# Optimization experiments

Measured on AMD Instinct MI355X. Metric: run time of the kernel, lower is better.

The kernel has to match this reference:

```python
import math
import jax, jax.numpy as jnp
from jax import lax

D_MODEL = 1024
BATCH = 2
SEQ = 16384
DEPTH = 2

N_A_LAYERS = DEPTH // 2
N_B_LAYERS = DEPTH - N_A_LAYERS
MEM_TOKENS = 256
D_FF = 2816
HEAD_DIM = 64
MEM_HEADS = 4
MEM_WIDTH = MEM_HEADS * HEAD_DIM
MLSTM_HEADS = 4
MLSTM_HEAD_DIM = 192
MLSTM_WIDTH = MLSTM_HEADS * MLSTM_HEAD_DIM
MLSTM_CHUNK = 128
CONV_WIDTH = 4
DILATED_GROUPS = ((128, 1), (512, 4), (2048, 16))
HEADS_PER_GROUP = 4
N_DIL_HEADS = HEADS_PER_GROUP * len(DILATED_GROUPS)
DIL_WIDTH = N_DIL_HEADS * HEAD_DIM
A_IN_WIDTH = 4 * MLSTM_WIDTH + 2 * MLSTM_HEADS + MEM_WIDTH
B_IN_WIDTH = DIL_WIDTH + MEM_WIDTH
NUM_BUCKETS = 32
MAX_DISTANCE = 2048
RMS_EPS = 1e-6
NEG_INF = -1e30
ATTN_SCALE = HEAD_DIM ** -0.5


def rms_norm(x, gain):
    xf = x.astype(jnp.float32)
    y = xf * lax.rsqrt(jnp.mean(xf * xf, axis=-1, keepdims=True) + RMS_EPS)
    return (y * gain.astype(jnp.float32)).astype(x.dtype)


def swiglu(h, w_gate, w_up, w_down):
    return (jax.nn.silu(h @ w_gate) * (h @ w_up)) @ w_down


def causal_conv(x, w):
    C = x.shape[-1]
    return lax.conv_general_dilated(x, w[:, None, :].astype(x.dtype), window_strides=(1,),
                                    padding=[(w.shape[0] - 1, 0)],
                                    dimension_numbers=('NWC', 'WIO', 'NWC'),
                                    feature_group_count=C)


def t5_causal_bucket(dist):
    max_exact = NUM_BUCKETS // 2
    d_f = jnp.maximum(dist, 1).astype(jnp.float32)
    large = max_exact + (jnp.log(d_f / max_exact) / math.log(MAX_DISTANCE / max_exact)
                         * (NUM_BUCKETS - max_exact)).astype(jnp.int32)
    large = jnp.minimum(large, NUM_BUCKETS - 1)
    return jnp.where(dist < max_exact, dist, large)


def mlstm_chunkwise(q, k, v, i_pre, f_pre):
    B, S, H, DK = q.shape
    DV = v.shape[-1]
    L = MLSTM_CHUNK
    NC = S // L
    f32 = jnp.float32

    def chunks(t):
        t = t.astype(f32).reshape(B, NC, L, H, *t.shape[3:])
        return jnp.moveaxis(t, 3, 2)

    qc = chunks(q)
    kc = chunks(k) * (DK ** -0.5)
    vc = chunks(v)
    ic = chunks(i_pre)
    logf = jax.nn.log_sigmoid(chunks(f_pre))
    b = jnp.cumsum(logf, axis=-1)
    b_last = b[..., -1]
    a = b_last[..., None] - b + ic

    def step(carry, xs):
        C, n, m = carry
        k_j, v_j, a_j, bl_j = xs
        m_new = jnp.maximum(bl_j + m, jnp.max(a_j, axis=-1))
        w = jnp.exp(a_j - m_new[..., None])
        decay = jnp.exp(bl_j + m - m_new)
        C_new = decay[..., None, None] * C + jnp.einsum('bhl,bhlk,bhlv->bhkv', w, k_j, v_j)
        n_new = decay[..., None] * n + jnp.einsum('bhl,bhlk->bhk', w, k_j)
        return (C_new, n_new, m_new), (C, n, m)

    init = (jnp.zeros((B, H, DK, DV), f32), jnp.zeros((B, H, DK), f32), jnp.zeros((B, H), f32))
    xs = (jnp.moveaxis(kc, 1, 0), jnp.moveaxis(vc, 1, 0), jnp.moveaxis(a, 1, 0), jnp.moveaxis(b_last, 1, 0))
    _, (C0, n0, m0) = lax.scan(step, init, xs)
    C0 = jnp.moveaxis(C0, 0, 1)
    n0 = jnp.moveaxis(n0, 0, 1)
    m0 = jnp.moveaxis(m0, 0, 1)

    causal = jnp.tril(jnp.ones((L, L), dtype=bool))
    Dlog = jnp.where(causal, b[..., :, None] - b[..., None, :] + ic[..., None, :], NEG_INF)
    g = b + m0[..., None]
    m_t = jnp.maximum(g, jnp.max(Dlog, axis=-1))
    W = jnp.exp(Dlog - m_t[..., None]) * jnp.einsum('bchtk,bchsk->bchts', qc, kc)
    inter = jnp.exp(g - m_t)
    num = jnp.einsum('bchts,bchsv->bchtv', W, vc) + inter[..., None] * jnp.einsum('bchtk,bchkv->bchtv', qc, C0)
    den = jnp.sum(W, axis=-1) + inter * jnp.einsum('bchtk,bchk->bcht', qc, n0)
    h = num / jnp.maximum(jnp.abs(den), jnp.exp(-m_t))[..., None]
    return jnp.moveaxis(h, 2, 3).reshape(B, S, H, DV)


def dilated_group_attention(q, k, v, bias_table, window, dilation):
    B, S, H, E = q.shape
    blk = window // dilation
    span = window
    Lp = -(-S // span) * span
    nb = Lp // span
    pad = ((0, 0), (0, Lp - S), (0, 0), (0, 0))

    def to_blocks(t):
        t = jnp.pad(t.astype(jnp.float32), pad).reshape(B, Lp // dilation, dilation, H, E)
        return jnp.transpose(t, (0, 2, 1, 3, 4)).reshape(B, dilation, nb, blk, H, E)

    qb = to_blocks(q)
    kb = to_blocks(k)
    vb = to_blocks(v)
    prev = lambda t: jnp.pad(t, ((0, 0), (0, 0), (1, 0), (0, 0), (0, 0), (0, 0)))[:, :, :-1]
    kk = jnp.concatenate([prev(kb), kb], axis=3)
    vv = jnp.concatenate([prev(vb), vb], axis=3)

    qi = jnp.arange(blk)[:, None]
    kj = jnp.arange(2 * blk)[None, :]
    m_off = qi + blk - kj
    band = (m_off >= 0) & (m_off <= blk)
    bucket = t5_causal_bucket(jnp.clip(m_off, 0, blk) * dilation)
    bias = jnp.transpose(bias_table.astype(jnp.float32)[bucket], (2, 0, 1))
    n_idx = jnp.arange(nb)[:, None, None]
    allowed = band[None] & ~((n_idx == 0) & (kj[None] < blk))

    s = jnp.einsum('brnqhe,brnkhe->brnhqk', qb, kk) * ATTN_SCALE + bias
    s = jnp.where(allowed[:, None], s, NEG_INF)
    mx = jnp.max(s, axis=-1, keepdims=True)
    p = jnp.exp(s - mx)
    den = jnp.sum(p, axis=-1)
    out = jnp.einsum('brnhqk,brnkhe->brnqhe', p, vv) / jnp.moveaxis(den, 3, 4)[..., None]
    lse = mx[..., 0] + jnp.log(den)

    out = jnp.transpose(out.reshape(B, dilation, Lp // dilation, H, E), (0, 2, 1, 3, 4)).reshape(B, Lp, H, E)[:, :S]
    lse = jnp.moveaxis(lse, 3, 4).reshape(B, dilation, Lp // dilation, H)
    lse = jnp.transpose(lse, (0, 2, 1, 3)).reshape(B, Lp, H)[:, :S]
    return out, lse


def memory_cross_attention(q_mem, mem_n, w_mem_kv, q_gain, k_gain):
    B, S, _ = q_mem.shape
    M = mem_n.shape[1]
    q = rms_norm(q_mem.reshape(B, S, MEM_HEADS, HEAD_DIM), q_gain)
    kv = mem_n @ w_mem_kv
    k = rms_norm(kv[..., :MEM_WIDTH].reshape(B, M, MEM_HEADS, HEAD_DIM), k_gain)
    v = kv[..., MEM_WIDTH:].reshape(B, M, MEM_HEADS, HEAD_DIM)
    s = jnp.einsum('bshe,bmhe->bhsm', q.astype(jnp.float32), k.astype(jnp.float32)) * ATTN_SCALE
    p = jax.nn.softmax(s, axis=-1)
    out = jnp.einsum('bhsm,bmhe->bshe', p, v.astype(jnp.float32))
    return out.reshape(B, S, MEM_WIDTH).astype(q_mem.dtype)


def mlstm_mixer(h, mem_n, w_in, conv_w, gate_bias, h_gain, w_out, w_mem_kv, mq_gain, mk_gain):
    B, S, _ = h.shape
    W = MLSTM_WIDTH
    p = h @ w_in
    qk = jax.nn.silu(causal_conv(p[..., :2 * W], conv_w))
    v = p[..., 2 * W:3 * W]
    o = p[..., 3 * W:4 * W]
    gates = p[..., 4 * W:4 * W + 2 * MLSTM_HEADS].astype(jnp.float32) + gate_bias.astype(jnp.float32)
    q_mem = p[..., 4 * W + 2 * MLSTM_HEADS:]
    heads = lambda t: t.reshape(B, S, MLSTM_HEADS, MLSTM_HEAD_DIM)
    cell = mlstm_chunkwise(heads(qk[..., :W]), heads(qk[..., W:]), heads(v),
                           gates[..., :MLSTM_HEADS], gates[..., MLSTM_HEADS:])
    cell = rms_norm(cell, h_gain).reshape(B, S, W)
    h_a = (jax.nn.sigmoid(o.astype(jnp.float32)) * cell).astype(h.dtype)
    h_m = memory_cross_attention(q_mem, mem_n, w_mem_kv, mq_gain, mk_gain)
    return jnp.concatenate([h_a, h_m], axis=-1) @ w_out


def dilated_mixer(h, mem_n, k_sh, v_sh, w_q, q_gain, w_out, rel_bias, w_mem_kv, mq_gain, mk_gain):
    B, S, _ = h.shape
    p = h @ w_q
    q_d = rms_norm(p[..., :DIL_WIDTH].reshape(B, S, len(DILATED_GROUPS), HEADS_PER_GROUP, HEAD_DIM), q_gain)
    outs, lses = [], []
    for g, (window, dilation) in enumerate(DILATED_GROUPS):
        table = rel_bias[:, g * HEADS_PER_GROUP:(g + 1) * HEADS_PER_GROUP]
        o_g, l_g = dilated_group_attention(q_d[:, :, g], k_sh[:, :, g], v_sh[:, :, g], table, window, dilation)
        outs.append(o_g)
        lses.append(l_g)
    outs = jnp.stack(outs, axis=2)
    alpha = jax.nn.softmax(jnp.stack(lses, axis=2), axis=2)
    h_d = (outs * alpha[..., None]).reshape(B, S, DIL_WIDTH).astype(h.dtype)
    h_m = memory_cross_attention(p[..., DIL_WIDTH:], mem_n, w_mem_kv, mq_gain, mk_gain)
    return jnp.concatenate([h_d, h_m], axis=-1) @ w_out


def setup_inputs(seed: int = 0) -> dict:
    key = jax.random.key(seed)
    ks = iter(jax.random.split(key, 40))
    nrm = lambda shape, scale: jax.random.normal(next(ks), shape, jnp.float32) * scale
    gain = lambda shape: 1.0 + nrm(shape, 0.02)
    D, F = D_MODEL, D_FF
    return {
        'x': nrm((BATCH, SEQ, D), 1.0),
        'mem': nrm((BATCH, MEM_TOKENS, D), 1.0),
        'ffn1_norm': gain((DEPTH, D)),
        'ffn1_w_gate': nrm((DEPTH, D, F), D ** -0.5),
        'ffn1_w_up': nrm((DEPTH, D, F), D ** -0.5),
        'ffn1_w_down': nrm((DEPTH, F, D), F ** -0.5),
        'ffn2_norm': gain((DEPTH, D)),
        'ffn2_w_gate': nrm((DEPTH, D, F), D ** -0.5),
        'ffn2_w_up': nrm((DEPTH, D, F), D ** -0.5),
        'ffn2_w_down': nrm((DEPTH, F, D), F ** -0.5),
        'mix_norm': gain((DEPTH, D)),
        'mem_norm': gain((DEPTH, D)),
        'w_mem_kv': nrm((DEPTH, D, 2 * MEM_WIDTH), D ** -0.5),
        'mem_q_norm': gain((DEPTH, HEAD_DIM)),
        'mem_k_norm': gain((DEPTH, HEAD_DIM)),
        'a_w_in': nrm((N_A_LAYERS, D, A_IN_WIDTH), D ** -0.5),
        'a_conv': nrm((N_A_LAYERS, CONV_WIDTH, 2 * MLSTM_WIDTH), CONV_WIDTH ** -0.5),
        'a_gate_bias': jnp.concatenate([nrm((N_A_LAYERS, MLSTM_HEADS), 0.1),
                                        3.0 + nrm((N_A_LAYERS, MLSTM_HEADS), 0.5)], axis=-1),
        'a_h_norm': gain((N_A_LAYERS, MLSTM_HEADS, MLSTM_HEAD_DIM)),
        'a_w_out': nrm((N_A_LAYERS, MLSTM_WIDTH + MEM_WIDTH, D), (MLSTM_WIDTH + MEM_WIDTH) ** -0.5),
        'b_w_q': nrm((N_B_LAYERS, D, B_IN_WIDTH), D ** -0.5),
        'b_q_norm': gain((N_B_LAYERS, HEAD_DIM)),
        'b_w_out': nrm((N_B_LAYERS, DIL_WIDTH + MEM_WIDTH, D), (DIL_WIDTH + MEM_WIDTH) ** -0.5),
        'kv_norm': gain((D,)),
        'w_kv': nrm((D, 2 * DIL_WIDTH), D ** -0.5),
        'kv_k_norm': gain((HEAD_DIM,)),
        'rel_bias': nrm((NUM_BUCKETS, N_DIL_HEADS), 0.3),
    }


def reference(x, mem, ffn1_norm, ffn1_w_gate, ffn1_w_up, ffn1_w_down,
              ffn2_norm, ffn2_w_gate, ffn2_w_up, ffn2_w_down,
              mix_norm, mem_norm, w_mem_kv, mem_q_norm, mem_k_norm,
              a_w_in, a_conv, a_gate_bias, a_h_norm, a_w_out,
              b_w_q, b_q_norm, b_w_out, kv_norm, w_kv, kv_k_norm, rel_bias):
    B, S, _ = x.shape
    n_groups = len(DILATED_GROUPS)
    k_sh = None
    v_sh = None
    for layer in range(DEPTH):
        x = x + 0.5 * swiglu(rms_norm(x, ffn1_norm[layer]), ffn1_w_gate[layer], ffn1_w_up[layer], ffn1_w_down[layer])
        h = rms_norm(x, mix_norm[layer])
        mem_n = rms_norm(mem, mem_norm[layer])
# ... rest of the reference not shown
```

## Files before the change

kernel.hip:

```cpp
#include <hip/hip_runtime.h>
#include <hip/hip_cooperative_groups.h>
#include <stdint.h>
#include <stdio.h>
namespace cg = cooperative_groups;

typedef unsigned short bf16_t;
typedef __attribute__((ext_vector_type(8))) short bf16x8;
typedef __attribute__((ext_vector_type(4))) float f32x4;
#define LAS __attribute__((address_space(3)))
#define VMWAIT() asm volatile("s_waitcnt vmcnt(0)" ::: "memory")

constexpr int kT = 32768, kS = 16384;
constexpr int NTHR = 512, NWAVE = 8;
constexpr float EPS = 1e-6f;

constexpr size_t GU_SZ = 5632ull * 1024, DN_SZ = 1024ull * 2816, KV_SZ = 1536ull * 1024, IN_SZ = 3584ull * 1024,
                 SQ_SZ = 1024ull * 1024, MKV_SZ = 512ull * 1024;
constexpr size_t W_GU0 = 0, W_GU1 = GU_SZ, W_GU2 = 2 * GU_SZ, W_KV = 3 * GU_SZ, W_GU3 = W_KV + KV_SZ,
                 W_DN0 = W_GU3 + GU_SZ, W_DN1 = W_DN0 + DN_SZ, W_DN2 = W_DN1 + DN_SZ, W_DN3 = W_DN2 + DN_SZ,
                 W_IN = W_DN3 + DN_SZ, W_AOUT = W_IN + IN_SZ, W_BQ = W_AOUT + SQ_SZ, W_BOUT = W_BQ + SQ_SZ,
                 W_MKV0 = W_BOUT + SQ_SZ, W_MKV1 = W_MKV0 + MKV_SZ, W_END = W_MKV1 + MKV_SZ;
constexpr size_t PSZ = (size_t)kT * 768 * 2;
constexpr size_t OFF_W = 0;
constexpr size_t OFF_XB = (W_END * 2 + 255) / 256 * 256;
// ... 179 lines not shown
struct Unit { int pm, pn; };
struct StaticOrder {
  int nM, nN, nwg, G, c;
  __device__ void init(int M, int N, int G_, int c_) { nM = M / G8_BM; nN = N / G8_BM; nwg = nM * nN; G = G_; c = c_; }
  __device__ bool next(int i, Unit& u) const {
    const long L = (long)i * G + c; if (L >= nwg) return false;
    int wgid = (int)L; { const int q = nwg / G8_NXCD, r = nwg % G8_NXCD, xcd = wgid % G8_NXCD, off = wgid / G8_NXCD; wgid = (xcd < r ? xcd * (q + 1) : r * (q + 1) + (xcd - r) * q) + off; }
    const int nig = G8_WGM * nN, gid = wgid / nig, fm = gid * G8_WGM, gsz = (nM - fm) < G8_WGM ? (nM - fm) : G8_WGM;
    u.pm = fm + ((wgid % nig) % gsz); u.pn = (wgid % nig) / gsz; return true;
  }
};

__device__ __forceinline__ float rstd_row(const float* ssq, size_t row) {
  const float4* q = (const float4*)(ssq + row * 16);
  float4 a = q[0], b = q[1], c = q[2], d = q[3];
  float s = ((a.x + a.y) + (a.z + a.w)) + ((b.x + b.y) + (b.z + b.w)) + ((c.x + c.y) + (c.z + c.w)) + ((d.x + d.y) + (d.z + d.w));
  return rsqrtf(s * (1.f / 1024.f) + EPS);
}
template <class Epi>
__device__ __forceinline__ void gemm8(const bf16_t* gA, const bf16_t* gBt, int M, int N, int K, const Epi& E, int coff = 0) {
  LAS unsigned char* lds = (LAS unsigned char*)smem;
  StaticOrder S; S.init(M, N, (int)gridDim.x, (int)((blockIdx.x + coff) % gridDim.x));
  const int tid = threadIdx.x, wid = __builtin_amdgcn_readfirstlane(tid >> 6), lane = tid & 63, wr = wid >> 2, wc = wid & 3, fr = lane & 15, fq = lane >> 4;
  const int nt = K / G8_BK;
  unsigned voffA[2], voffB[2];
#pragma unroll
  for (int i = 0; i < 2; ++i) { int R, C; stage_rc(tid * 16 + i * 8192, R, C); const int Rb = Epi::PERM ? ((R & ~31) + perm32(R & 31)) : R;
    voffA[i] = (unsigned)(R * K + C) * 2u; voffB[i] = (unsigned)(Rb * K + C) * 2u; }
  const size_t kstep = (size_t)(G8_BK * 2);
  const size_t hstep = (size_t)G8_HALF * K * 2;
  const size_t tstep = 2 * hstep;
  const unsigned ldsw = (unsigned)wid * 1024u;
  const int aoff = lds_byte(wr * 64 + fr, fq * 8), boff = lds_byte(wc * 32 + fr, fq * 8);
#define PG8_SA(b, h) (((b) * 2 + (h)) * G8_HTB)
#define PG8_SB(b, h) ((4 + (b) * 2 + (h)) * G8_HTB)
#define PG8_STAGE(bufoff, gbase, voff) do { _Pragma("unroll") for (int _i = 0; _i < 2; ++_i) \
    __builtin_amdgcn_global_load_lds((const unsigned*)((const char*)(gbase) + (voff)[_i]), (LAS unsigned*)(lds + (bufoff) + ldsw + _i * 8192), 16, 0, 0); } while (0)
#define PG8_LDA(dst, b, h) do { _Pragma("unroll") for (int m = 0; m < 4; ++m) _Pragma("unroll") for (int k = 0; k < 2; ++k) dst[m][k] = *(const LAS bf16x8*)(lds + PG8_SA(b, h) + aoff + m * 2048 + k * 1024); } while (0)
#define PG8_LDB(dst, b, h) do { _Pragma("unroll") for (int n = 0; n < 2; ++n) _Pragma("unroll") for (int k = 0; k < 2; ++k) dst[n][k] = *(const LAS bf16x8*)(lds + PG8_SB(b, h) + boff + n * 2048 + k * 1024); } while (0)
#define PG8_MMA(ai, bj, At, Bt) do { __builtin_amdgcn_s_setprio(1); _Pragma("unroll") for (int m = 0; m < 4; ++m) _Pragma("unroll") for (int n = 0; n < 2; ++n) _Pragma("unroll") for (int k = 0; k < 2; ++k) \
    acc[ai][bj][m][n] = __builtin_amdgcn_mfma_f32_16x16x32_bf16(Bt[n][k], At[m][k], acc[ai][bj][m][n], 0, 0, 0); __builtin_amdgcn_s_setprio(0); } while (0)
#define PG8_WAIT_V(n) asm volatile("s_waitcnt vmcnt(" #n ")" ::: "memory")
#define PG8_WAIT_L(n) asm volatile("s_waitcnt lgkmcnt(" #n ")" ::: "memory")
#define PG8_BAR __builtin_amdgcn_s_barrier()
#define PG8_SCHED __builtin_amdgcn_sched_barrier(0)
  Unit cur, nxt; int ui = 0;
  if (E.ssq != nullptr) {
    float* sRs = (float*)(smem + 132096);
    Unit uu;
    for (int i = 0; S.next(i, uu); ++i)
      if (tid < 256) sRs[i * 256 + tid] = rstd_row(E.ssq, (size_t)uu.pm * 256 + tid);
    __syncthreads();
  }
  if (!S.next(0, cur)) return;
  f32x4 acc[2][2][4][2];
#pragma unroll
  for (int a = 0; a < 2; ++a)
#pragma unroll
    for (int b = 0; b < 2; ++b)
#pragma unroll
      for (int m = 0; m < 4; ++m)
#pragma unroll
        for (int n = 0; n < 2; ++n) acc[a][b][m][n] = (f32x4){0.f, 0.f, 0.f, 0.f};
  bf16x8 At[4][2], B0[2][2], B1[2][2];
  const char* cA = (const char*)gA + (size_t)cur.pm * tstep; const char* cB = (const char*)gBt + (size_t)cur.pn * tstep;
  PG8_STAGE(PG8_SB(0, 0), cB, voffB); PG8_STAGE(PG8_SA(0, 0), cA, voffA); PG8_STAGE(PG8_SB(0, 1), cB + hstep, voffB); PG8_STAGE(PG8_SA(0, 1), cA + hstep, voffA);
  if (wr == 1) PG8_BAR;
  PG8_WAIT_V(4); PG8_BAR;
  PG8_STAGE(PG8_SB(1, 0), cB + kstep, voffB); PG8_STAGE(PG8_SA(1, 0), cA + kstep, voffA); PG8_STAGE(PG8_SB(1, 1), cB + hstep + kstep, voffB);
  PG8_WAIT_V(6); PG8_BAR;
  for (;;) {
    const bool has_next = S.next(ui + 1, nxt);
    const char* nA = has_next ? (const char*)gA + (size_t)nxt.pm * tstep : cA; const char* nB = has_next ? (const char*)gBt + (size_t)nxt.pn * tstep : cB;
    for (int t = 0; t < nt; t += 2) {
      const bool last = (t == nt - 2);
      const char* a1 = cA + (size_t)(t + 1) * kstep;
      const char* a2 = last ? nA : cA + (size_t)(t + 2) * kstep; const char* b2 = last ? nB : cB + (size_t)(t + 2) * kstep;
      const char* a3 = a2 + kstep; const char* b3 = b2 + kstep;
      PG8_LDB(B0, 0, 0); PG8_SCHED; PG8_LDA(At, 0, 0); PG8_STAGE(PG8_SA(1, 1), a1 + hstep, voffA);
      PG8_WAIT_L(8); PG8_BAR; PG8_WAIT_L(0); PG8_MMA(0, 0, At, B0); PG8_BAR; PG8_SCHED;
      PG8_LDB(B1, 0, 1); PG8_STAGE(PG8_SB(0, 0), b2, voffB);
      PG8_BAR; PG8_WAIT_L(0); PG8_MMA(0, 1, At, B1); PG8_BAR;
      PG8_LDA(At, 0, 1); PG8_STAGE(PG8_SA(0, 0), a2, voffA);
      PG8_BAR; PG8_WAIT_L(0); PG8_MMA(1, 0, At, B0); PG8_BAR; PG8_SCHED;
      PG8_STAGE(PG8_SB(0, 1), b2 + hstep, voffB);
      PG8_WAIT_V(6); PG8_BAR; PG8_MMA(1, 1, At, B1); PG8_BAR;
      PG8_LDB(B0, 1, 0); PG8_SCHED; PG8_LDA(At, 1, 0); PG8_STAGE(PG8_SA(0, 1), a2 + hstep, voffA);
      PG8_WAIT_L(8); PG8_BAR; PG8_WAIT_L(0); PG8_MMA(0, 0, At, B0); PG8_BAR; PG8_SCHED;
      PG8_LDB(B1, 1, 1); PG8_STAGE(PG8_SB(1, 0), b3, voffB);
      PG8_BAR; PG8_WAIT_L(0); PG8_MMA(0, 1, At, B1); PG8_BAR;
      PG8_LDA(At, 1, 1); PG8_STAGE(PG8_SA(1, 0), a3, voffA);
      PG8_BAR; PG8_WAIT_L(0); PG8_MMA(1, 0, At, B0); PG8_BAR; PG8_SCHED;
      PG8_STAGE(PG8_SB(1, 1), b3 + hstep, voffB);
      PG8_WAIT_V(6); PG8_BAR; PG8_MMA(1, 1, At, B1); PG8_BAR;
    }
    E(acc, cur, ui, wr, wc, fr, fq);
    if (!has_next) break;
#pragma unroll
    for (int a = 0; a < 2; ++a)
#pragma unroll
      for (int b = 0; b < 2; ++b)
#pragma unroll
        for (int m = 0; m < 4; ++m)
#pragma unroll
          for (int n = 0; n < 2; ++n) acc[a][b][m][n] = (f32x4){0.f, 0.f, 0.f, 0.f};
    cur = nxt; cA = nA; cB = nB; ++ui;
  }
  PG8_WAIT_V(0);
  if (wr == 0) PG8_BAR;
  PG8_BAR;
#undef PG8_SA
#undef PG8_SB
#undef PG8_STAGE
#undef PG8_LDA
#undef PG8_LDB
#undef PG8_MMA
#undef PG8_WAIT_V
#undef PG8_WAIT_L
#undef PG8_BAR
#undef PG8_SCHED
}

typedef f32x4 Acc8[2][2][4][2];
__device__ __forceinline__ float sumq4(float v) {
  v += __shfl_xor(v, 16); v += __shfl_xor(v, 32);
  return v;
}
__device__ __forceinline__ void rstd8(int ui, int wr, int fr, float (&rs)[2][4]) {
  const float* sRs = (const float*)(smem + 132096) + ui * 256 + wr * 64 + fr;
#pragma unroll
  for (int ai = 0; ai < 2; ++ai)
#pragma unroll
    for (int m = 0; m < 4; ++m) rs[ai][m] = sRs[ai * 128 + m * 16];
}
__device__ __forceinline__ uint4 pack8(f32x4 a, f32x4 b) {
  uint4 o; o.x = pack2(a[0], a[1]); o.y = pack2(a[2], a[3]); o.z = pack2(b[0], b[1]); o.w = pack2(b[2], b[3]); return o;
}
__device__ __forceinline__ void epi8_swiglu(const Acc8& acc, const Unit& u, int ui, int wr, int wc, int fr, int fq, const float* ssq, bf16_t* H) {
  float rs8[2][4];
  rstd8(ui, wr, fr, rs8);
#pragma unroll
  for (int ai = 0; ai < 2; ++ai)
#pragma unroll
    for (int m = 0; m < 4; ++m) {
      const size_t row = (size_t)u.pm * 256 + ai * 128 + wr * 64 + m * 16 + fr;
      const float rs = rs8[ai][m];
      f32x4 h0, h1;
#pragma unroll
      for (int jj = 0; jj < 4; ++jj) {
        float g0 = acc[ai][0][m][0][jj] * rs, u0 = acc[ai][1][m][0][jj] * rs, g1 = acc[ai][0][m][1][jj] * rs, u1 = acc[ai][1][m][1][jj] * rs;
        h0[jj] = g0 * __builtin_amdgcn_rcpf(1.f + __expf(-g0)) * u0;
        h1[jj] = g1 * __builtin_amdgcn_rcpf(1.f + __expf(-g1)) * u1;
      }
      { typedef unsigned u32x4_t __attribute__((ext_vector_type(4))); const uint4 hv = pack8(h0, h1); u32x4_t hv4 = {hv.x, hv.y, hv.z, hv.w};
        __builtin_nontemporal_store(hv4, (u32x4_t*)(H + row * 2816 + u.pn * 128 + wc * 32 + fq * 8)); }
    }
}
__device__ __forceinline__ void epi8_plain(const Acc8& acc, const Unit& u, int ui, int wr, int wc, int fr, int fq, const float* ssq, bf16_t* dst, int ld, int col0) {
  float rs8[2][4];
  rstd8(ui, wr, fr, rs8);
#pragma unroll
  for (int ai = 0; ai < 2; ++ai)
#pragma unroll
    for (int m = 0; m < 4; ++m) {
      const size_t row = (size_t)u.pm * 256 + ai * 128 + wr * 64 + m * 16 + fr;
      const float rs = rs8[ai][m];
#pragma unroll
      for (int bj = 0; bj < 2; ++bj)
        *(uint4*)(dst + row * ld + col0 + bj * 128 + wc * 32 + fq * 8) = pack8(acc[ai][bj][m][0] * rs, acc[ai][bj][m][1] * rs);
    }
}
__device__ __forceinline__ void epi8_headnorm(const Acc8& acc, const Unit& u, int ui, int wr, int wc, int fr, int fq, const float* ssq, const float* gain,
                                              float scale, bf16_t* dst, int ld, int colbase) {
  f32x4 gn[2][2];
#pragma unroll
  for (int bj = 0; bj < 2; ++bj)
#pragma unroll
    for (int n = 0; n < 2; ++n) gn[bj][n] = *(const f32x4*)(gain + bj * 32 + fq * 8 + n * 4) * scale;
  VMWAIT();
  float rs8[2][4];
  rstd8(ui, wr, fr, rs8);
#pragma unroll
  for (int ai = 0; ai < 2; ++ai)
#pragma unroll
    for (int m = 0; m < 4; ++m) {
      const size_t row = (size_t)u.pm * 256 + ai * 128 + wr * 64 + m * 16 + fr;
      const float rs = rs8[ai][m];
      float ss = 0.f;
#pragma unroll
      for (int bj = 0; bj < 2; ++bj)
#pragma unroll
        for (int n = 0; n < 2; ++n) {
          const f32x4 a = acc[ai][bj][m][n];
          ss += a[0] * a[0] + a[1] * a[1] + a[2] * a[2] + a[3] * a[3];
        }
      ss = sumq4(ss) * rs * rs;
      const float r2 = rsqrtf(ss * (1.f / 64.f) + EPS) * rs;
#pragma unroll
      for (int bj = 0; bj < 2; ++bj)
        *(uint4*)(dst + row * ld + colbase + wc * 64 + bj * 32 + fq * 8) = pack8(acc[ai][bj][m][0] * r2 * gn[bj][0], acc[ai][bj][m][1] * r2 * gn[bj][1]);
    }
}

struct Epi8Swiglu {
  static constexpr bool PERM = true;
  const float* ssq; bf16_t* H;
  __device__ __forceinline__ void operator()(const Acc8& acc, const Unit& u, int ui, int wr, int wc, int fr, int fq) const { epi8_swiglu(acc, u, ui, wr, wc, fr, fq, ssq, H); }
};
struct Epi8Resid {
  static constexpr bool PERM = false;
  static constexpr const float* ssq = nullptr;
  const float* xin; float* xout; bf16_t* xb; float* ssqo; float scale;
  __device__ __forceinline__ void operator()(const Acc8& acc, const Unit& u, int ui, int wr, int wc, int fr, int fq) const {
#pragma unroll
    for (int ai = 0; ai < 2; ++ai)
#pragma unroll
      for (int mh = 0; mh < 2; ++mh) {
        f32x4 xv[2][2][2];
#pragma unroll
        for (int m2 = 0; m2 < 2; ++m2)
#pragma unroll
          for (int bj = 0; bj < 2; ++bj)
#pragma unroll
            for (int n = 0; n < 2; ++n)
              xv[m2][bj][n] = *(const f32x4*)(xin + ((size_t)u.pm * 256 + ai * 128 + wr * 64 + (mh * 2 + m2) * 16 + fr) * 1024 + u.pn * 256 + bj * 128 + wc * 32 + n * 16 + fq * 4);
        VMWAIT();
#pragma unroll
        for (int m2 = 0; m2 < 2; ++m2) {
          const int m = mh * 2 + m2;
          const size_t row = (size_t)u.pm * 256 + ai * 128 + wr * 64 + m * 16 + fr;
          float ss = 0.f;
#pragma unroll
          for (int bj = 0; bj < 2; ++bj)
#pragma unroll
            for (int n = 0; n < 2; ++n) {
              const size_t idx = row * 1024 + u.pn * 256 + bj * 128 + wc * 32 + n * 16 + fq * 4;
              f32x4 v = xv[m2][bj][n] + acc[ai][bj][m][n] * scale;
              __builtin_nontemporal_store(v, (f32x4*)(xout + idx));
              if (xb != nullptr) { uint2 o; o.x = pack2(v[0], v[1]); o.y = pack2(v[2], v[3]); *(uint2*)(xb + idx) = o; }
              ss += v[0] * v[0] + v[1] * v[1] + v[2] * v[2] + v[3] * v[3];
            }
          ss = sumq4(ss);
          if (fq == 0 && xb != nullptr) ssqo[row * 16 + u.pn * 4 + wc] = ss;
        }
      }
  }
};
struct Epi8InProj {
  static constexpr bool PERM = true;
  const float* ssq; bf16_t* Pbase; bf16_t* Cat; float* G; const float* mq_gain; const float* gate_bias;
  __device__ __forceinline__ void operator()(const Acc8& acc, const Unit& u, int ui, int wr, int wc, int fr, int fq) const {
    if (u.pn < 12) {
      const int arr = u.pn / 3, c0 = (u.pn - arr * 3) * 256;
      epi8_plain(acc, u, ui, wr, wc, fr, fq, ssq, Pbase + (size_t)arr * kT * 768, 768, c0);
    } else if (u.pn == 12) {
      epi8_headnorm(acc, u, ui, wr, wc, fr, fq, ssq, mq_gain, 0.125f, Cat, 1024, 768);
    } else if (wc == 0) {
      float rs8[2][4];
      rstd8(ui, wr, fr, rs8);
      if (fq == 0) {
#pragma unroll
        for (int ai = 0; ai < 2; ++ai)
#pragma unroll
          for (int m = 0; m < 4; ++m) {
            const size_t row = (size_t)u.pm * 256 + ai * 128 + wr * 64 + m * 16 + fr;
            *(f32x4*)(G + row * 8) = acc[ai][0][m][0] * rs8[ai][m];
            *(f32x4*)(G + row * 8 + 4) = acc[ai][0][m][1] * rs8[ai][m];
          }
      }
    }
  }
};
struct Epi8KvFfn {
  static constexpr bool PERM = true;
  const float* ssq; bf16_t* H; bf16_t* Ksh; bf16_t* Vtmp; const float* kgain;
  __device__ __forceinline__ void operator()(const Acc8& acc, const Unit& u, int ui, int wr, int wc, int fr, int fq) const {
    if (u.pn < 22) epi8_swiglu(acc, u, ui, wr, wc, fr, fq, ssq, H);
    else if (u.pn < 25) epi8_headnorm(acc, u, ui, wr, wc, fr, fq, ssq, kgain, 1.f, Ksh, 768, (u.pn - 22) * 256);
    else epi8_plain(acc, u, ui, wr, wc, fr, fq, ssq, Vtmp, 768, (u.pn - 25) * 256);
  }
};
struct Epi8QProj {
  static constexpr bool PERM = true;
  const float* ssq; bf16_t* Cat; const float* qgain; const float* mqgain;
  __device__ __forceinline__ void operator()(const Acc8& acc, const Unit& u, int ui, int wr, int wc, int fr, int fq) const {
    epi8_headnorm(acc, u, ui, wr, wc, fr, fq, ssq, (u.pn < 3) ? qgain : mqgain, 0.125f, Cat, 1024, u.pn * 256);
  }
};
struct Epi8MemKv {
  static constexpr bool PERM = true;
  const float* ssq; bf16_t* Kmem; bf16_t* Vtok; const float* kgain;
  __device__ __forceinline__ void operator()(const Acc8& acc, const Unit& u, int ui, int wr, int wc, int fr, int fq) const {
    if (u.pn == 0) epi8_headnorm(acc, u, ui, wr, wc, fr, fq, ssq, kgain, 1.f, Kmem, 256, 0);
    else epi8_plain(acc, u, ui, wr, wc, fr, fq, ssq, Vtok, 256, 0);
  }
};
__device__ __forceinline__ void memv_transpose(const bf16_t* Vtok, bf16_t* VmT) {
  for (int i = blockIdx.x * NTHR + threadIdx.x; i < 2 * 512 * 256; i += gridDim.x * NTHR) {
    const int mm = i & 255, e = (i >> 8) & 255, lb = i >> 16;
    VmT[i] = Vtok[((size_t)lb * 256 + mm) * 256 + e];
  }
}

__device__ __forceinline__ void phase_vtranspose(const bf16_t* Vtmp, bf16_t* VshT) {
  bf16_t* sT = (bf16_t*)smem;
  const int tid = threadIdx.x;
  for (int item = blockIdx.x; item < 256 * 12; item += gridDim.x) {
    const int head = item % 12, tt = item / 12, tokbase = tt * 128, b = tokbase / kS, pos0 = tokbase - b * kS;
    const int g = head >> 2, d = 1 << (2 * g);
    __syncthreads();
    for (int it = tid; it < 128 * 8; it += NTHR) {
      const int t = it >> 3, e8 = (it & 7) * 8;
      uint4 v = *(const uint4*)(Vtmp + (size_t)(tokbase + t) * 768 + head * 64 + e8);
      sT[(e8 + 0) * 136 + t] = (bf16_t)(v.x & 0xffff); sT[(e8 + 1) * 136 + t] = (bf16_t)(v.x >> 16);
      sT[(e8 + 2) * 136 + t] = (bf16_t)(v.y & 0xffff); sT[(e8 + 3) * 136 + t] = (bf16_t)(v.y >> 16);
      sT[(e8 + 4) * 136 + t] = (bf16_t)(v.z & 0xffff); sT[(e8 + 5) * 136 + t] = (bf16_t)(v.z >> 16);
      sT[(e8 + 6) * 136 + t] = (bf16_t)(v.w & 0xffff); sT[(e8 + 7) * 136 + t] = (bf16_t)(v.w >> 16);
    }
    __syncthreads();
    for (int pc = tid; pc < 64 * 16; pc += NTHR) {
      const int e = pc >> 4, piece = pc & 15;
      const int rr = (g == 0) ? 0 : (g == 1) ? (piece >> 2) : piece;
      const int s8 = (g == 0) ? piece : (g == 1) ? (piece & 3) : 0;
      const bf16_t* src = sT + e * 136 + rr;
      uint4 o;
      o.x = (uint32_t)src[(s8 * 8 + 0) * d] | ((uint32_t)src[(s8 * 8 + 1) * d] << 16);
      o.y = (uint32_t)src[(s8 * 8 + 2) * d] | ((uint32_t)src[(s8 * 8 + 3) * d] << 16);
      o.z = (uint32_t)src[(s8 * 8 + 4) * d] | ((uint32_t)src[(s8 * 8 + 5) * d] << 16);
      o.w = (uint32_t)src[(s8 * 8 + 6) * d] | ((uint32_t)src[(s8 * 8 + 7) * d] << 16);
      *(uint4*)(VshT + ((size_t)(b * 12 + head) * 64 + e) * kS + rr * (kS / d) + pos0 / d + s8 * 8) = o;
    }
  }
}

__device__ __forceinline__ bf16x8 u4_to_frag(uint4 v) { return __builtin_bit_cast(bf16x8, v); }
__device__ __forceinline__ uint4 mul_bf16x8(uint4 a, uint4 b) {
  uint4 o;
  o.x = pack2(bflo(a.x) * bflo(b.x), bfhi(a.x) * bfhi(b.x));
  o.y = pack2(bflo(a.y) * bflo(b.y), bfhi(a.y) * bfhi(b.y));
  o.z = pack2(bflo(a.z) * bflo(b.z), bfhi(a.z) * bfhi(b.z));
  o.w = pack2(bflo(a.w) * bflo(b.w), bfhi(a.w) * bfhi(b.w));
  return o;
}

__device__ __forceinline__ void phase_prep(const Params& P) {
  const bf16_t* Pk = (const bf16_t*)(P.ws + OFF_R1) + (size_t)kT * 768;
  const bf16_t* Pv = Pk + (size_t)kT * 768;
  bf16_t* kc = (bf16_t*)(P.ws + OFF_XB);
  bf16_t* kTt = (bf16_t*)(P.ws + OFF_R2);
  bf16_t* VT = kTt + (size_t)kT * 768;
  const float* G = (const float*)(P.ws + OFF_G);
  float* uArr = (float*)(P.ws + OFF_U);
  float* bArr = (float*)(P.ws + OFF_BC);
  bf16_t* eW = (bf16_t*)(P.ws + OFF_EW);
  float* umaxA = (float*)(P.ws + OFF_UMAX);
  float* blA = (float*)(P.ws + OFF_BL);
  bf16_t* sX = (bf16_t*)smem;
  float* sF = (float*)(smem + 51200);
  const int tid = threadIdx.x;
  const float kscale = 0.07216878364870322f;
  for (int item = blockIdx.x; item < 1024; item += gridDim.x) {
    const int bh = item >> 7, c = item & 127, b = bh >> 2, h = bh & 3;
    const size_t tok0 = (size_t)b * kS + (size_t)c * 128;
    __syncthreads();
    float ig = 0.f;
    if (tid < 128) {
      ig = G[(tok0 + tid) * 8 + h] + P.a_gate_bias[h];
      float fg = G[(tok0 + tid) * 8 + 4 + h] + P.a_gate_bias[4 + h];
      sF[tid] = fminf(fg, 0.f) - log1pf(__expf(-fabsf(fg)));
    }
    __syncthreads();
    float bt = 0.f;
    if (tid < 128) for (int s2 = 0; s2 <= tid; ++s2) bt += sF[s2];
    const float ut = ig - bt;
    __syncthreads();
    if (tid < 128) sF[tid] = ut;
    __syncthreads();
    float um = -3.0e38f;
    for (int s2 = 0; s2 < 128; ++s2) um = fmaxf(um, sF[s2]);
    if (tid < 128) {
      uArr[(size_t)item * 128 + tid] = ut;
      bArr[(size_t)item * 128 + tid] = bt;
      eW[(size_t)item * 128 + tid] = f2bf(__expf(ut - um));
      if (tid == 127) blA[item] = bt;
      if (tid == 0) umaxA[item] = um;
    }
    for (int it = tid; it < 128 * 24; it += NTHR) {
      const int t = it / 24, ch = (it - t * 24) * 8;
      const int spos = c * 128 + t;
      const bf16_t* src = Pk + (tok0 + t) * 768 + h * 192 + ch;
      uint4 xv[4];
// ... 54 lines not shown
  const float* umaxA = (const float*)(P.ws + OFF_UMAX);
  const float* blA = (const float*)(P.ws + OFF_BL);
  float* m0A = (float*)(P.ws + OFF_M0);
  bf16_t* C0T = (bf16_t*)(P.ws + OFF_R1) + (size_t)kT * 768;
  const int lane = threadIdx.x & 63, wid = threadIdx.x >> 6, nw = gridDim.x * NWAVE;
  const int r = lane & 15, q = lane >> 4;
  for (int unit = wid * gridDim.x + blockIdx.x; unit < 416; unit += nw) {
    const int bh = unit / 52, rem = unit - bh * 52, mv = rem >> 2, nk = rem & 3;
    const bf16_t* vt_base = VT + ((size_t)bh * 128 * 192 + (mv < 12 ? mv : 0) * 16 + r) * 128 + q * 8;
    const bf16_t* kt_base = kTt + ((size_t)bh * 128 * 192 + nk * 48 + r) * 128 + q * 8;
    const bf16_t* ew_base = eW + (size_t)bh * 128 * 128 + q * 8;
    bf16_t* c0_base = C0T + ((size_t)bh * 128 * 208 + mv * 16 + q * 4) * 192 + nk * 48 + r;
    f32x4 acc[3];
#pragma unroll
    for (int n = 0; n < 3; ++n) acc[n] = (f32x4){0.f, 0.f, 0.f, 0.f};
    float m = 0.f;
    uint4 A[4], B[3][4], E[4];
    float bl, um;
#define SCAN_LOAD(A_, B_, E_, bl_, um_, cc)                                                            \
  do {                                                                                                 \
    _Pragma("unroll") for (int ks = 0; ks < 4; ++ks) {                                                 \
      A_[ks] = *(const uint4*)(vt_base + (size_t)(cc) * 192 * 128 + ks * 32);                          \
      E_[ks] = *(const uint4*)(ew_base + (size_t)(cc) * 128 + ks * 32);                                \
      _Pragma("unroll") for (int n = 0; n < 3; ++n)                                                    \
        B_[n][ks] = *(const uint4*)(kt_base + (size_t)(cc) * 192 * 128 + (size_t)n * 16 * 128 + ks * 32); \
    }                                                                                                  \
    bl_ = blA[bh * 128 + (cc)]; um_ = umaxA[bh * 128 + (cc)];                                          \
  } while (0)
    SCAN_LOAD(A, B, E, bl, um, 0);
    VMWAIT();
    for (int c = 0; c < 128; ++c) {
#pragma unroll
      for (int n = 0; n < 3; ++n)
#pragma unroll
        for (int j = 0; j < 4; ++j) c0_base[(size_t)c * 208 * 192 + j * 192 + n * 16] = f2bf(acc[n][j]);
      if (rem == 0 && lane == 0) m0A[bh * 128 + c] = m;
      uint4 nA[4], nB[3][4], nE[4];
      float nbl = 0.f, num = 0.f;
      const int cn = (c + 1 < 128) ? c + 1 : c;
      SCAN_LOAD(nA, nB, nE, nbl, num, cn);
      const float mn = fmaxf(bl + m, bl + um);
      const float decay = __expf(bl + m - mn), sc = __expf(um + bl - mn);
      m = mn;
      f32x4 U[3];
#pragma unroll
      for (int n = 0; n < 3; ++n) U[n] = (f32x4){0.f, 0.f, 0.f, 0.f};
#pragma unroll
      for (int ks = 0; ks < 4; ++ks) {
        uint4 af;
        if (mv < 12) af = mul_bf16x8(A[ks], E[ks]);
        else af = (r == 0) ? E[ks] : make_uint4(0u, 0u, 0u, 0u);
#pragma unroll
        for (int n = 0; n < 3; ++n)
          U[n] = __builtin_amdgcn_mfma_f32_16x16x32_bf16(u4_to_frag(af), u4_to_frag(B[n][ks]), U[n], 0, 0, 0);
      }
#pragma unroll
      for (int n = 0; n < 3; ++n)
#pragma unroll
        for (int j = 0; j < 4; ++j) acc[n][j] = acc[n][j] * decay + sc * U[n][j];
      VMWAIT();
#pragma unroll
      for (int ks = 0; ks < 4; ++ks) {
        A[ks] = nA[ks]; E[ks] = nE[ks];
#pragma unroll
        for (int n = 0; n < 3; ++n) B[n][ks] = nB[n][ks];
      }
      bl = nbl; um = num;
    }
#undef SCAN_LOAD
  }
}

__device__ __forceinline__ void phase_chunk(const Params& P) {
  const bf16_t* Pq = (const bf16_t*)(P.ws + OFF_R1);
  const bf16_t* Po = Pq + (size_t)3 * kT * 768;
  const bf16_t* C0T = Pq + (size_t)kT * 768;
  const bf16_t* kc = (const bf16_t*)(P.ws + OFF_XB);
  const bf16_t* VT = (const bf16_t*)(P.ws + OFF_R2) + (size_t)kT * 768;
  const float* uArr = (const float*)(P.ws + OFF_U);
  const float* bArr = (const float*)(P.ws + OFF_BC);
  const float* m0A = (const float*)(P.ws + OFF_M0);
  bf16_t* Cat = (bf16_t*)(P.ws + OFF_CAT);
  bf16_t* sQ = (bf16_t*)smem;
  float* sU = (float*)(smem + 51200);
  float* sMx = (float*)(smem + 51712);
  float* sBt = (float*)(smem + 52224);
  float* sCw = (float*)(smem + 52736);
  const int tid = threadIdx.x, lane = tid & 63, wid = tid >> 6, r = lane & 15, q = lane >> 4;
  bf16_t* sWw = (bf16_t*)(smem + 55808) + wid * (16 * 136);
  for (int item = blockIdx.x; item < 1024; item += gridDim.x) {
    const int bh = item >> 7, c = item & 127, b = bh >> 2, h = bh & 3;
    const size_t tok0 = (size_t)b * kS + (size_t)c * 128;
    __syncthreads();
    for (int i = tid; i < 768; i += NTHR) { int j = i / 192, ch = i - j * 192; sCw[i] = P.a_conv[j * 1536 + h * 192 + ch]; }
    if (tid < 128) { sU[tid] = uArr[(size_t)item * 128 + tid]; sBt[tid] = bArr[(size_t)item * 128 + tid]; }
    const float m0 = m0A[item];
    __syncthreads();
    if (tid < 128) {
      float mx = m0;
      for (int s2 = 0; s2 <= tid; ++s2) mx = fmaxf(mx, sU[s2]);
      sMx[tid] = mx;
    }
    for (int it = tid; it < 128 * 24; it += NTHR) {
      const int t = it / 24, ch = (it - t * 24) * 8;
      const int spos = c * 128 + t;
      const bf16_t* src = Pq + (tok0 + t) * 768 + h * 192 + ch;
      float a[8] = {0.f, 0.f, 0.f, 0.f, 0.f, 0.f, 0.f, 0.f};
#pragma unroll
      for (int j = 0; j < 4; ++j) {
        uint4 xv = make_uint4(0u, 0u, 0u, 0u);
        if (spos - 3 + j >= 0) xv = *(const uint4*)(src - (ptrdiff_t)(3 - j) * 768);
        const float* w = sCw + j * 192 + ch;
        a[0] += w[0] * bflo(xv.x); a[1] += w[1] * bfhi(xv.x); a[2] += w[2] * bflo(xv.y); a[3] += w[3] * bfhi(xv.y);
        a[4] += w[4] * bflo(xv.z); a[5] += w[5] * bfhi(xv.z); a[6] += w[6] * bflo(xv.w); a[7] += w[7] * bfhi(xv.w);
      }
#pragma unroll
      for (int e = 0; e < 8; ++e) a[e] = a[e] / (1.f + __expf(-a[e]));
      uint4 o; o.x = pack2(a[0], a[1]); o.y = pack2(a[2], a[3]); o.z = pack2(a[4], a[5]); o.w = pack2(a[6], a[7]);
      *(uint4*)(sQ + t * 200 + ch) = o;
    }
    __syncthreads();
    {
      const int t0 = wid * 16, nmax = t0 >> 4, ks2max = (t0 + 15) >> 5;
      {
        bf16x8 Qf[6];
#pragma unroll
        for (int ks = 0; ks < 6; ++ks) Qf[ks] = *(const bf16x8*)(sQ + (t0 + r) * 200 + ks * 32 + q * 8);
        float mxr[4];
#pragma unroll
        for (int j = 0; j < 4; ++j) mxr[j] = sMx[t0 + q * 4 + j];
#pragma unroll
        for (int n = 0; n < 8; ++n) {
          f32x4 sa = (f32x4){0.f, 0.f, 0.f, 0.f};
          if (n <= nmax) {
            uint4 Kf[6];
#pragma unroll
            for (int ks = 0; ks < 6; ++ks) Kf[ks] = *(const uint4*)(kc + (tok0 + n * 16 + r) * 768 + h * 192 + ks * 32 + q * 8);
#pragma unroll
            for (int ks = 0; ks < 6; ++ks) sa = __builtin_amdgcn_mfma_f32_16x16x32_bf16(Qf[ks], u4_to_frag(Kf[ks]), sa, 0, 0, 0);
          }
          const int scol = n * 16 + r;
          const float us = sU[scol];
#pragma unroll
          for (int j = 0; j < 4; ++j) {
            const int trow = t0 + q * 4 + j;
            float w = (n <= nmax && scol <= trow) ? __expf(us - mxr[j]) * sa[j] : 0.f;
            sWw[(q * 4 + j) * 136 + scol] = f2bf(w);
          }
        }
      }
      f32x4 acc[13];
#pragma unroll
      for (int nv = 0; nv < 13; ++nv) acc[nv] = (f32x4){0.f, 0.f, 0.f, 0.f};
#pragma unroll 1
      for (int ks = 0; ks < 6; ++ks) {
        const bf16x8 qf = *(const bf16x8*)(sQ + (t0 + r) * 200 + ks * 32 + q * 8);
        uint4 Bf[13];
#pragma unroll
        for (int nv = 0; nv < 13; ++nv) Bf[nv] = *(const uint4*)(C0T + ((size_t)item * 208 + nv * 16 + r) * 192 + ks * 32 + q * 8);
#pragma unroll
        for (int nv = 0; nv < 13; ++nv) acc[nv] = __builtin_amdgcn_mfma_f32_16x16x32_bf16(qf, u4_to_frag(Bf[nv]), acc[nv], 0, 0, 0);
      }
#pragma unroll
      for (int j = 0; j < 4; ++j) {
        const float inter = __expf(m0 - sMx[t0 + q * 4 + j]);
#pragma unroll
        for (int nv = 0; nv < 13; ++nv) acc[nv][j] *= inter;
      }
#pragma unroll 1
      for (int ks2 = 0; ks2 <= ks2max; ++ks2) {
        const bf16x8 wf = *(const bf16x8*)(sWw + r * 136 + ks2 * 32 + q * 8);
        uint4 Bf[12];
#pragma unroll
        for (int nv = 0; nv < 12; ++nv) Bf[nv] = *(const uint4*)(VT + ((size_t)item * 192 + nv * 16 + r) * 128 + ks2 * 32 + q * 8);
#pragma unroll
        for (int nv = 0; nv < 12; ++nv) acc[nv] = __builtin_amdgcn_mfma_f32_16x16x32_bf16(wf, u4_to_frag(Bf[nv]), acc[nv], 0, 0, 0);
        const uint32_t one2 = (r == 0) ? 0x3F803F80u : 0u;
        acc[12] = __builtin_amdgcn_mfma_f32_16x16x32_bf16(wf, u4_to_frag(make_uint4(one2, one2, one2, one2)), acc[12], 0, 0, 0);
      }
      float hg[12];
#pragma unroll
      for (int nv = 0; nv < 12; ++nv) hg[nv] = P.a_h_norm[h * 192 + nv * 16 + r];
#pragma unroll 1
      for (int j = 0; j < 4; ++j) {
        const int trow = t0 + q * 4 + j;
        const size_t tok = tok0 + trow;
        float og[12];
#pragma unroll
        for (int nv = 0; nv < 12; ++nv) og[nv] = bf2f(Po[tok * 768 + h * 192 + nv * 16 + r]);
        float accj[13];
#pragma unroll
        for (int nv = 0; nv < 13; ++nv) accj[nv] = (j == 0) ? acc[nv][0] : (j == 1) ? acc[nv][1] : (j == 2) ? acc[nv][2] : acc[nv][3];
        const float den = __shfl(accj[12], lane & 48);
        const float mt = sBt[trow] + sMx[trow];
        const float inv = 1.f / fmaxf(fabsf(den), __expf(-mt));
        float ss = 0.f;
#pragma unroll
        for (int nv = 0; nv < 12; ++nv) { accj[nv] *= inv; ss += accj[nv] * accj[nv]; }
        ss = sum16(ss);
        const float rstd = rsqrtf(ss * (1.f / 192.f) + EPS);
        VMWAIT();
#pragma unroll
        for (int nv = 0; nv < 12; ++nv)
          Cat[tok * 1024 + h * 192 + nv * 16 + r] = f2bf(accj[nv] * rstd * hg[nv] * sigmoidf_(og[nv]));
      }
    }
  }
}

__device__ __forceinline__ float t5_bias(const float* rel_bias, int dist, int head) {
  int bucket;
  if (dist < 16) bucket = dist;
  else {
    int large = 16 + (int)(logf((float)dist / 16.f) / 4.852030263919617f * 16.f);
    bucket = large < 31 ? large : 31;
  }
  return rel_bias[bucket * 12 + head];
}

__device__ __forceinline__ void memattn_mfma(const Params& P, int layer, int gw, int nw) {
  bf16_t* Cat = (bf16_t*)(P.ws + OFF_CAT);
  const bf16_t* Kmem = (const bf16_t*)(P.ws + OFF_KMEM) + (size_t)layer * 512 * 256;
  const bf16_t* VmT = (const bf16_t*)(P.ws + OFF_VMEM) + (size_t)layer * 512 * 256;
  const int lane = threadIdx.x & 63, wid = threadIdx.x >> 6, r = lane & 15, q = lane >> 4;
  bf16_t* sP = (bf16_t*)smem + wid * (16 * 264);
  if (gw < 0) return;
  for (int item = gw; item < (kT / 16) * 4; item += nw) {
    const int head = item & 3;
    const size_t tok0 = (size_t)(item >> 2) * 16;
    const int b = (int)(tok0 / kS);
    bf16_t* qbase = Cat + tok0 * 1024 + 768 + head * 64;
    const uint4 qf0 = *(const uint4*)(qbase + (size_t)r * 1024 + q * 8);
    const uint4 qf1 = *(const uint4*)(qbase + (size_t)r * 1024 + 32 + q * 8);
    const bf16_t* Kb = Kmem + (size_t)b * 256 * 256 + head * 64 + q * 8;
    f32x4 sa[16];
#pragma unroll
    for (int n = 0; n < 16; ++n) {
      const uint4 k0 = *(const uint4*)(Kb + (size_t)(n * 16 + r) * 256);
      const uint4 k1 = *(const uint4*)(Kb + (size_t)(n * 16 + r) * 256 + 32);
      sa[n] = __builtin_amdgcn_mfma_f32_16x16x32_bf16(u4_to_frag(qf0), u4_to_frag(k0), (f32x4){0.f, 0.f, 0.f, 0.f}, 0, 0, 0);
      sa[n] = __builtin_amdgcn_mfma_f32_16x16x32_bf16(u4_to_frag(qf1), u4_to_frag(k1), sa[n], 0, 0, 0);
      if ((n & 3) == 3) __builtin_amdgcn_sched_barrier(0);
    }
    float inv[4];
#pragma unroll
    for (int j = 0; j < 4; ++j) {
      float mx = sa[0][j];
#pragma unroll
      for (int n = 1; n < 16; ++n) mx = fmaxf(mx, sa[n][j]);
      mx = max16(mx);
      float sum = 0.f;
#pragma unroll
      for (int n = 0; n < 16; ++n) {
        float p = __expf(sa[n][j] - mx);
        sum += p;
        sP[(q * 4 + j) * 264 + n * 16 + r] = f2bf(p);
      }
      inv[j] = 1.f / sum16(sum);
    }
    f32x4 o[4];
#pragma unroll
    for (int ne = 0; ne < 4; ++ne) o[ne] = (f32x4){0.f, 0.f, 0.f, 0.f};
    const bf16_t* Vb = VmT + (size_t)(b * 4 + head) * 64 * 256 + q * 8;
#pragma unroll
    for (int ks = 0; ks < 8; ++ks) {
      const bf16x8 pf = *(const bf16x8*)(sP + r * 264 + ks * 32 + q * 8);
#pragma unroll
      for (int ne = 0; ne < 4; ++ne) {
        const uint4 vf = *(const uint4*)(Vb + (size_t)(ne * 16 + r) * 256 + ks * 32);
        o[ne] = __builtin_amdgcn_mfma_f32_16x16x32_bf16(pf, u4_to_frag(vf), o[ne], 0, 0, 0);
      }
      if (ks & 1) __builtin_amdgcn_sched_barrier(0);
    }
    VMWAIT();
#pragma unroll
    for (int ne = 0; ne < 4; ++ne)
#pragma unroll
      for (int j = 0; j < 4; ++j) qbase[(size_t)(q * 4 + j) * 1024 + ne * 16 + r] = f2bf(o[ne][j] * inv[j]);
  }
}

__device__ __forceinline__ void dilated_slab(const Params& P, int pass, int sidx, int b, int p0, int hg, const float* sBias,
                                             float* sLse, bf16_t* sP) {
  bf16_t* Cat = (bf16_t*)(P.ws + OFF_CAT);
  const bf16_t* Ksh = (const bf16_t*)(P.ws + OFF_R2);
  const bf16_t* VshT = Ksh + (size_t)kT * 768;
  const int lane = threadIdx.x & 63, r = lane & 15, q = lane >> 4;
  const int g = sidx >> 4, i = sidx & 15, d = 1 << (2 * g), head = g * 4 + hg;
  const int r_res = (g == 0) ? 0 : (g == 1) ? (i >> 2) : i;
  const int sig0 = (g == 0) ? (p0 + 16 * i) : (g == 1) ? ((p0 >> 2) + 16 * (i & 3)) : (p0 >> 4);
  const size_t tokq = (size_t)b * kS + (size_t)(sig0 + r) * d + r_res;
  const uint4 qf0 = *(const uint4*)(Cat + tokq * 1024 + head * 64 + q * 8);
  const uint4 qf1 = *(const uint4*)(Cat + tokq * 1024 + head * 64 + 32 + q * 8);
  f32x4 sa[10];
  sa[0] = (f32x4){0.f, 0.f, 0.f, 0.f};
#pragma unroll
  for (int n = 1; n < 10; ++n) {
    int sigk = sig0 - 144 + n * 16 + r;
    sigk = sigk < 0 ? 0 : sigk;
    const bf16_t* kp = Ksh + ((size_t)b * kS + (size_t)sigk * d + r_res) * 768 + head * 64 + q * 8;
    const uint4 k0 = *(const uint4*)kp;
    const uint4 k1 = *(const uint4*)(kp + 32);
    sa[n] = __builtin_amdgcn_mfma_f32_16x16x32_bf16(u4_to_frag(qf0), u4_to_frag(k0), (f32x4){0.f, 0.f, 0.f, 0.f}, 0, 0, 0);
    sa[n] = __builtin_amdgcn_mfma_f32_16x16x32_bf16(u4_to_frag(qf1), u4_to_frag(k1), sa[n], 0, 0, 0);
  }
  float scl[4];
#pragma unroll
  for (int j = 0; j < 4; ++j) {
    float mx = -1e30f;
#pragma unroll
    for (int n = 1; n < 10; ++n) {
      const int mo = 144 + q * 4 + j - n * 16 - r;
      const int sigk = sig0 - 144 + n * 16 + r;
      const bool ok = (mo >= 0) && (mo <= 128) && (sigk >= 0);
      const float sv = ok ? (sa[n][j] + sBias[g * 132 + (ok ? mo : 0)]) : -1e30f;
      sa[n][j] = sv;
      mx = fmaxf(mx, sv);
    }
    mx = max16(mx);
    float sum = 0.f;
#pragma unroll
    for (int n = 1; n < 10; ++n) {
      const float p = (sa[n][j] > -1e29f) ? __expf(sa[n][j] - mx) : 0.f;
      sa[n][j] = p;
      sum += p;
    }
    sum = sum16(sum);
    const float lse = mx + __logf(sum);
    const int pw = (sig0 + q * 4 + j) * d + r_res - p0;
    if (pass == 0) {
      if (r == 0) sLse[g * 256 + pw] = lse;
// ... 254 lines not shown
```

Baseline: 3.929 ms.

## Stage mLSTM C0T and VT tiles in shared memory and drop nontemporal stores

In the mLSTM chunk kernel, the inter-chunk state (C0T) and value (VT) operands are now loaded cooperatively into LDS in 64-wide k-slices. Waves then read their MFMA B fragments from LDS instead of each wave reloading the same fragments from global memory. This is meant to cut redundant global traffic, at the cost of extra __syncthreads barriers and loss of the ks2max early exit for the load phase. Separately, nontemporal stores for the SwiGLU hidden output and the residual output are replaced with ordinary stores so the data can stay in cache for the consumers.

```diff
diff --git a/kernel.hip b/kernel.hip
--- a/kernel.hip
+++ b/kernel.hip
@@ -355,8 +355,7 @@
         h0[jj] = g0 * __builtin_amdgcn_rcpf(1.f + __expf(-g0)) * u0;
         h1[jj] = g1 * __builtin_amdgcn_rcpf(1.f + __expf(-g1)) * u1;
       }
-      { typedef unsigned u32x4_t __attribute__((ext_vector_type(4))); const uint4 hv = pack8(h0, h1); u32x4_t hv4 = {hv.x, hv.y, hv.z, hv.w};
-        __builtin_nontemporal_store(hv4, (u32x4_t*)(H + row * 2816 + u.pn * 128 + wc * 32 + fq * 8)); }
+      *(uint4*)(H + row * 2816 + u.pn * 128 + wc * 32 + fq * 8) = pack8(h0, h1);
     }
 }
 __device__ __forceinline__ void epi8_plain(const Acc8& acc, const Unit& u, int ui, int wr, int wc, int fr, int fq, const float* ssq, bf16_t* dst, int ld, int col0) {
@@ -439,7 +438,7 @@
             for (int n = 0; n < 2; ++n) {
               const size_t idx = row * 1024 + u.pn * 256 + bj * 128 + wc * 32 + n * 16 + fq * 4;
               f32x4 v = xv[m2][bj][n] + acc[ai][bj][m][n] * scale;
-              __builtin_nontemporal_store(v, (f32x4*)(xout + idx));
+              *(f32x4*)(xout + idx) = v;
               if (xb != nullptr) { uint2 o; o.x = pack2(v[0], v[1]); o.y = pack2(v[2], v[3]); *(uint2*)(xb + idx) = o; }
               ss += v[0] * v[0] + v[1] * v[1] + v[2] * v[2] + v[3] * v[3];
             }
@@ -800,14 +799,22 @@
       f32x4 acc[13];
 #pragma unroll
       for (int nv = 0; nv < 13; ++nv) acc[nv] = (f32x4){0.f, 0.f, 0.f, 0.f};
+      bf16_t* sB = (bf16_t*)(smem + 90624);
 #pragma unroll 1
-      for (int ks = 0; ks < 6; ++ks) {
-        const bf16x8 qf = *(const bf16x8*)(sQ + (t0 + r) * 200 + ks * 32 + q * 8);
-        uint4 Bf[13];
-#pragma unroll
-        for (int nv = 0; nv < 13; ++nv) Bf[nv] = *(const uint4*)(C0T + ((size_t)item * 208 + nv * 16 + r) * 192 + ks * 32 + q * 8);
-#pragma unroll
-        for (int nv = 0; nv < 13; ++nv) acc[nv] = __builtin_amdgcn_mfma_f32_16x16x32_bf16(qf, u4_to_frag(Bf[nv]), acc[nv], 0, 0, 0);
+      for (int kp = 0; kp < 3; ++kp) {
+        __syncthreads();
+        for (int i = tid; i < 208 * 8; i += NTHR) {
+          const int row = i >> 3, c8 = (i & 7) * 8;
+          *(uint4*)(sB + row * 72 + c8) = *(const uint4*)(C0T + ((size_t)item * 208 + row) * 192 + kp * 64 + c8);
+        }
+        __syncthreads();
+#pragma unroll
+        for (int e = 0; e < 2; ++e) {
+          const bf16x8 qf = *(const bf16x8*)(sQ + (t0 + r) * 200 + (kp * 2 + e) * 32 + q * 8);
+#pragma unroll
+          for (int nv = 0; nv < 13; ++nv)
+            acc[nv] = __builtin_amdgcn_mfma_f32_16x16x32_bf16(qf, *(const bf16x8*)(sB + (nv * 16 + r) * 72 + e * 32 + q * 8), acc[nv], 0, 0, 0);
+        }
       }
 #pragma unroll
       for (int j = 0; j < 4; ++j) {
@@ -816,15 +823,25 @@
         for (int nv = 0; nv < 13; ++nv) acc[nv][j] *= inter;
       }
 #pragma unroll 1
-      for (int ks2 = 0; ks2 <= ks2max; ++ks2) {
-        const bf16x8 wf = *(const bf16x8*)(sWw + r * 136 + ks2 * 32 + q * 8);
-        uint4 Bf[12];
-#pragma unroll
-        for (int nv = 0; nv < 12; ++nv) Bf[nv] = *(const uint4*)(VT + ((size_t)item * 192 + nv * 16 + r) * 128 + ks2 * 32 + q * 8);
-#pragma unroll
-        for (int nv = 0; nv < 12; ++nv) acc[nv] = __builtin_amdgcn_mfma_f32_16x16x32_bf16(wf, u4_to_frag(Bf[nv]), acc[nv], 0, 0, 0);
-        const uint32_t one2 = (r == 0) ? 0x3F803F80u : 0u;
-        acc[12] = __builtin_amdgcn_mfma_f32_16x16x32_bf16(wf, u4_to_frag(make_uint4(one2, one2, one2, one2)), acc[12], 0, 0, 0);
+      for (int sp = 0; sp < 2; ++sp) {
+        __syncthreads();
+        for (int i = tid; i < 192 * 8; i += NTHR) {
+          const int row = i >> 3, c8 = (i & 7) * 8;
+          *(uint4*)(sB + row * 72 + c8) = *(const uint4*)(VT + ((size_t)item * 192 + row) * 128 + sp * 64 + c8);
+        }
+        __syncthreads();
+        if (sp * 2 <= ks2max) {
+          const uint32_t one2 = (r == 0) ? 0x3F803F80u : 0u;
+          const bf16x8 onef = u4_to_frag(make_uint4(one2, one2, one2, one2));
+#pragma unroll
+          for (int e = 0; e < 2; ++e) {
+            const bf16x8 wf = *(const bf16x8*)(sWw + r * 136 + (sp * 2 + e) * 32 + q * 8);
+#pragma unroll
+            for (int nv = 0; nv < 12; ++nv)
+              acc[nv] = __builtin_amdgcn_mfma_f32_16x16x32_bf16(wf, *(const bf16x8*)(sB + (nv * 16 + r) * 72 + e * 32 + q * 8), acc[nv], 0, 0, 0);
+            acc[12] = __builtin_amdgcn_mfma_f32_16x16x32_bf16(wf, onef, acc[12], 0, 0, 0);
+          }
+        }
       }
       float hg[12];
 #pragma unroll
```

Result: no change. 3.855 ms (-1.9%).
